# Performance work log

Hardware: AMD Instinct MI355X
Metric: run time of the kernel (lower is better)

## Reference

```python
import jax, jax.numpy as jnp
from jax import lax
import numpy as np

D_MODEL = 1024
BATCH = 4
SEQ = 4096
DEPTH = 4
DEC_BATCH = 8
DEC_SEQ = 8192

N_EVEN = (DEPTH + 1) // 2
N_ODD = DEPTH // 2
NORM_EPS = 1e-6
CHUNK = 64
Q_BLOCK = 128

GLA_HEADS = 4
GLA_DK = D_MODEL // 8
GLA_DV = D_MODEL // 4
GLA_LR = 16
GLA_GATE_NORM = 16.0
GLA_K_TOT = GLA_HEADS * GLA_DK
GLA_V_TOT = GLA_HEADS * GLA_DV

POOL_GROUPS = 4
POOL_WINDOWS = (2, 4, 8, 16)
POOL_DG = D_MODEL // 8
POOL_W = POOL_GROUPS * POOL_DG

MLA_HEADS = 8
MLA_NOPE = D_MODEL // 16
MLA_ROPE = D_MODEL // 32
MLA_DV = D_MODEL // 16
MLA_Q_LORA = 3 * D_MODEL // 8
MLA_KV_LORA = D_MODEL // 4
MLA_W = MLA_HEADS * MLA_DV
ROPE_THETA = 10000.0

ML_HEADS = 4
ML_DH = D_MODEL // 8
ML_W = ML_HEADS * ML_DH

E_SPLITS = (GLA_K_TOT, GLA_K_TOT, GLA_V_TOT, GLA_V_TOT, 2 * GLA_LR, POOL_W, POOL_W)
E_COLS = sum(E_SPLITS)
E_OUT = GLA_V_TOT + POOL_W
O_SPLITS = (MLA_Q_LORA, MLA_KV_LORA, MLA_ROPE, MLA_W, ML_W, ML_W, ML_W, ML_W, 4 * ML_HEADS, ML_W)
O_COLS = sum(O_SPLITS)
O_OUT = MLA_W + ML_W


F32 = jnp.float32


def rmsnorm(x, g):
    xf = x.astype(F32)
    y = xf * lax.rsqrt(jnp.mean(xf * xf, axis=-1, keepdims=True) + NORM_EPS) * g.astype(F32)
    return y.astype(x.dtype)


def head_rmsnorm(o, g):
    y = o * lax.rsqrt(jnp.mean(o * o, axis=-1, keepdims=True) + NORM_EPS) * g.astype(F32)
    B, H, S, d = y.shape
    return y.transpose(0, 2, 1, 3).reshape(B, S, H * d)


def split_cols(z, sizes):
    idx = [int(i) for i in np.cumsum(sizes)[:-1]]
    return jnp.split(z, idx, axis=-1)


def to_heads(t, n_heads):
    B, S, _ = t.shape
    return t.reshape(B, S, n_heads, -1).transpose(0, 2, 1, 3)


def flip_seq(t):
    return jnp.flip(t, axis=2)


def chunk_first(t):
    B, H, S = t.shape[:3]
    t = t.reshape(B, H, S // CHUNK, CHUNK, *t.shape[3:])
    return jnp.moveaxis(t, 2, 0)


def chunk_last(t):
    t = jnp.moveaxis(t, 0, 2)
    B, H, N, L = t.shape[:4]
    return t.reshape(B, H, N * L, *t.shape[4:])


def gla_scan(q, k, v, log_a, inclusive):
    B, H, S, dk = q.shape
    dv = v.shape[-1]
    mask = jnp.tril(jnp.ones((CHUNK, CHUNK), bool), 0 if inclusive else -1)

    def step(state, inp):
        qc, kc, vc, ac = inp
        b = jnp.cumsum(ac, axis=-2)
        b_last = b[..., -1:, :]
        qe = qc * jnp.exp(b)
        a = jnp.einsum('bhid,bhjd->bhij', qe, kc * jnp.exp(-b))
        a = jnp.where(mask, a, 0.0)
        o = jnp.einsum('bhij,bhjv->bhiv', a, vc) + jnp.einsum('bhid,bhdv->bhiv', qe, state)
        state = (jnp.exp(b_last)[..., 0, :, None] * state
                 + jnp.einsum('bhjd,bhjv->bhdv', kc * jnp.exp(b_last - b), vc))
        return state, o

    init = jnp.zeros((B, H, dk, dv), F32)
    _, o = lax.scan(step, init, (chunk_first(q), chunk_first(k), chunk_first(v), chunk_first(log_a)))
    return chunk_last(o)


def mlstm_scan(q, k, v, log_i, log_f, inclusive):
    B, H, S, dk = q.shape
    dv = v.shape[-1]
    mask = jnp.tril(jnp.ones((CHUNK, CHUNK), bool), 0 if inclusive else -1)

    def step(carry, inp):
        C, n, m = carry
        qc, kc, vc, li, lf = inp
        b = jnp.cumsum(lf, axis=-1)
        g = b[..., -1]
        d = jnp.where(mask, b[..., :, None] - b[..., None, :] + li[..., None, :], -jnp.inf)
        inter = b + m[..., None]
        m_t = jnp.maximum(inter, jnp.max(d, axis=-1))
        s = jnp.einsum('bhid,bhjd->bhij', qc, kc) * jnp.exp(d - m_t[..., None])
        e = jnp.exp(inter - m_t)
        num = jnp.einsum('bhij,bhjv->bhiv', s, vc) + e[..., None] * jnp.einsum('bhid,bhdv->bhiv', qc, C)
        den = jnp.sum(s, axis=-1) + e * jnp.einsum('bhid,bhd->bhi', qc, n)
        h = num / jnp.maximum(jnp.abs(den), jnp.exp(-m_t))[..., None]
        lw = g[..., None] - b + li
        m_new = jnp.maximum(g + m, jnp.max(lw, axis=-1))
        wk = jnp.exp(lw - m_new[..., None])
        decay = jnp.exp(g + m - m_new)
        C = decay[..., None, None] * C + jnp.einsum('bhj,bhjd,bhjv->bhdv', wk, kc, vc)
        n = decay[..., None] * n + jnp.einsum('bhj,bhjd->bhd', wk, kc)
        return (C, n, m_new), h

    init = (jnp.zeros((B, H, dk, dv), F32), jnp.zeros((B, H, dk), F32), jnp.zeros((B, H), F32))
    _, h = lax.scan(step, init, (chunk_first(q), chunk_first(k), chunk_first(v),
                                 chunk_first(log_i), chunk_first(log_f)))
    return chunk_last(h)


def multiscale_pool(u, pool_w, pool_scale):
    B, S, _ = u.shape
    ug = u.astype(F32).reshape(B, S, POOL_GROUPS, POOL_DG)
    cs = jnp.concatenate([jnp.zeros_like(ug[:, :1]), jnp.cumsum(ug, axis=1)], axis=1)
    pos = jnp.arange(S)
    outs = []
    for gi, w in enumerate(POOL_WINDOWS):
        lo = jnp.clip(pos - w // 2, 0, S)
        hi = jnp.clip(pos + w // 2, 0, S)
        csg = cs[:, :, gi]
        win_sum = jnp.take(csg, hi, axis=1) - jnp.take(csg, lo, axis=1)
        cnt = (hi - lo).astype(F32)[None, :, None]
        outs.append(win_sum / cnt - ug[:, :, gi])
    pooled = jnp.stack(outs, axis=2)
    mixed = jnp.einsum('bsgc,gcd->bsgd', pooled, pool_w.astype(F32)).reshape(B, S, POOL_W)
    return mixed * pool_scale.astype(F32)


def rope_tables(S):
    inv = ROPE_THETA ** (-jnp.arange(0, MLA_ROPE, 2, dtype=F32) / MLA_ROPE)
    ang = jnp.arange(S, dtype=F32)[:, None] * inv[None, :]
    return jnp.cos(ang), jnp.sin(ang)


def apply_rope(x, cos, sin):
    xf = x.astype(F32)
    x1, x2 = jnp.split(xf, 2, axis=-1)
    return jnp.concatenate([x1 * cos - x2 * sin, x2 * cos + x1 * sin], axis=-1).astype(x.dtype)


def mla_attention(q_nope, q_rope, k_nope, k_rope, v):
    B, S, H, _ = q_nope.shape
    scale = (MLA_NOPE + MLA_ROPE) ** -0.5
    nb = S // Q_BLOCK

    def blocks(t):
        return jnp.moveaxis(t.reshape(B, nb, Q_BLOCK, *t.shape[2:]), 1, 0)

    def attend(qs):
        qn, qr = qs
        s = (jnp.einsum('bqhd,bkhd->bhqk', qn, k_nope, preferred_element_type=F32)
             + jnp.einsum('bqhr,bkr->bhqk', qr, k_rope, preferred_element_type=F32)) * scale
        p = jax.nn.softmax(s, axis=-1)
        return jnp.einsum('bhqk,bkhd->bqhd', p.astype(v.dtype), v)

    o = lax.map(attend, (blocks(q_nope), blocks(q_rope)))
    return jnp.moveaxis(o, 0, 1).reshape(B, S, H * MLA_DV)


def even_layer(h, w_in, a_up, a_bias, gla_norm_g, pool_w, pool_scale, w_out):
    B, S, _ = h.shape
    z = h @ w_in
    q, k, v, gla_gate, a_lr, pool_u, pool_gate = split_cols(z, E_SPLITS)
    q = to_heads(q, GLA_HEADS).astype(F32) * GLA_DK ** -0.5
    k = to_heads(k, GLA_HEADS).astype(F32)
    v = to_heads(v, GLA_HEADS).astype(F32)
    lr_f, lr_b = jnp.split(a_lr, 2, axis=-1)
    log_a_f = jax.nn.log_sigmoid((lr_f @ a_up[0] + a_bias[0]).astype(F32)) / GLA_GATE_NORM
    log_a_b = jax.nn.log_sigmoid((lr_b @ a_up[1] + a_bias[1]).astype(F32)) / GLA_GATE_NORM
    log_a_f = to_heads(log_a_f, GLA_HEADS)
    log_a_b = to_heads(log_a_b, GLA_HEADS)
    o = (gla_scan(q, k, v, log_a_f, True)
         + flip_seq(gla_scan(flip_seq(q), flip_seq(k), flip_seq(v), flip_seq(log_a_b), False)))
    gla_out = head_rmsnorm(o, gla_norm_g).astype(h.dtype) * jax.nn.silu(gla_gate)
    pool_out = multiscale_pool(pool_u, pool_w, pool_scale).astype(h.dtype) * jax.nn.silu(pool_gate)
    return jnp.concatenate([gla_out, pool_out], axis=-1) @ w_out


def odd_layer(h, cos, sin, w_in, q_norm_g, q_up, kv_norm_g, kv_up, if_bias, ml_norm_g, w_out):
    B, S, _ = h.shape
    z = h @ w_in
    cq, ckv, k_rope, mla_gate, mq, mk, mv, mo, mif, ml_gate = split_cols(z, O_SPLITS)
    qh = (rmsnorm(cq, q_norm_g) @ q_up).reshape(B, S, MLA_HEADS, MLA_NOPE + MLA_ROPE)
    q_nope, q_rope = qh[..., :MLA_NOPE], qh[..., MLA_NOPE:]
    kvh = (rmsnorm(ckv, kv_norm_g) @ kv_up).reshape(B, S, MLA_HEADS, MLA_NOPE + MLA_DV)
    k_nope, v_mla = kvh[..., :MLA_NOPE], kvh[..., MLA_NOPE:]
    q_rope = apply_rope(q_rope, cos[:, None, :], sin[:, None, :])
    k_rope = apply_rope(k_rope, cos, sin)
    mla_out = mla_attention(q_nope, q_rope, k_nope, k_rope, v_mla) * jax.nn.silu(mla_gate)
    q = to_heads(mq, ML_HEADS).astype(F32)
    k = to_heads(mk, ML_HEADS).astype(F32) * ML_DH ** -0.5
    v = to_heads(mv, ML_HEADS).astype(F32)
    gates = (mif.astype(F32) + if_bias.astype(F32)).reshape(B, S, 4, ML_HEADS).transpose(2, 0, 3, 1)
    li_f, li_b = gates[0], gates[1]
    lf_f, lf_b = jax.nn.log_sigmoid(gates[2]), jax.nn.log_sigmoid(gates[3])
    hm = (mlstm_scan(q, k, v, li_f, lf_f, True)
          + flip_seq(mlstm_scan(flip_seq(q), flip_seq(k), flip_seq(v), flip_seq(li_b), flip_seq(lf_b), False)))
    ml_out = head_rmsnorm(hm, ml_norm_g) * jax.nn.sigmoid(mo.astype(F32))
    ml_out = ml_out.astype(h.dtype) * jax.nn.silu(ml_gate)
    return jnp.concatenate([mla_out.astype(h.dtype), ml_out], axis=-1) @ w_out


def trunk(x, norm_g, final_norm_g, e_w_in, e_gla_a_up, e_gla_a_bias, e_gla_norm_g, e_pool_w,
          e_pool_scale, e_w_out, o_w_in, o_q_norm_g, o_q_up, o_kv_norm_g, o_kv_up, o_if_bias,
          o_mlstm_norm_g, o_w_out):
    S = x.shape[1]
    cos, sin = rope_tables(S)
    for layer in range(DEPTH):
        h = rmsnorm(x, norm_g[layer])
        i = layer // 2
        if layer % 2 == 0:
            y = even_layer(h, e_w_in[i], e_gla_a_up[i], e_gla_a_bias[i], e_gla_norm_g[i],
                           e_pool_w[i], e_pool_scale[i], e_w_out[i])
        else:
            y = odd_layer(h, cos, sin, o_w_in[i], o_q_norm_g[i], o_q_up[i], o_kv_norm_g[i], o_kv_up[i],
                          o_if_bias[i], o_mlstm_norm_g[i], o_w_out[i])
        x = x + y.astype(x.dtype)
    return rmsnorm(x, final_norm_g)


def setup_inputs(seed: int = 0) -> dict:
    key = jax.random.key(seed)
    ks = jax.random.split(key, 24)
# ... rest of the reference not shown
```

## Files before the change

kernel.hip:

```cpp
#include <hip/hip_runtime.h>
#include <hip/hip_cooperative_groups.h>
#include <cstdio>
namespace cg = cooperative_groups;

#ifndef SINGLE_LAUNCH
#define SINGLE_LAUNCH 1
#endif
#ifndef PHMASK
#define PHMASK 0xFFFF
#endif
#define PH_ON(b) ((PHMASK >> (b)) & 1)
#ifndef PROBE_GEMM
#define PROBE_GEMM 0
#endif
#ifndef PROBE_ATTN
#define PROBE_ATTN 0
#endif
#ifndef PROBE_CHAIN
#define PROBE_CHAIN 0
#endif
#ifndef PROBE_A
#define PROBE_A 0
#endif
#ifndef PROBE_B
#define PROBE_B 0
#endif
#ifndef PROBE_MLCHAIN
#define PROBE_MLCHAIN 0
#endif

typedef unsigned short bf16_t;
typedef __attribute__((ext_vector_type(8))) short bf16x8;
typedef __attribute__((ext_vector_type(4))) float f32x4;
typedef __attribute__((ext_vector_type(4))) unsigned short us4;

constexpr int T_TOK = 81920;
constexpr int T_P = 16384;
constexpr int DM = 1024;
constexpr int NE = 4128, NE_PAD = 4352;
constexpr int NO = 4272, NO_PAD = 4352;
constexpr float EPS = 1e-6f;
constexpr int NPHASE = 26;
constexpr int LDS_BYTES = 72 * 1024;

struct Params {
  const float *x_prompt, *x_sample, *norm_g, *final_norm_g, *e_w_in, *e_a_up, *e_a_bias, *e_gla_norm_g,
      *e_pool_w, *e_pool_scale, *e_w_out, *o_w_in, *o_q_norm_g, *o_q_up, *o_kv_norm_g, *o_kv_up, *o_if_bias,
      *o_ml_norm_g, *o_w_out;
  float* out;
  bf16_t *WinE, *WinO, *WoutE, *WoutO, *QupT, *KVupT, *PoolWT, *AupT;
  int* counters;
  unsigned* bar;
  float* SSQ;
  bf16_t *Qb, *Kt, *VtE, *Gb, *LRb, *PUb, *PGb, *TMP, *QEb, *KdTb;
  float* EB;
  bf16_t *CQb, *CKVb, *KRb, *MGb, *MQb, *MKb, *MKt, *MVt, *MOb, *MLGb, *NUMIf, *NUMIb, *Qa, *KNb, *VtA;
  float *MIF, *EBI, *WKg, *DENI, *DEC;
  int ph_lo, ph_hi;
};

typedef __bf16 hbf2 __attribute__((ext_vector_type(2)));
typedef float hf2 __attribute__((ext_vector_type(2)));
__device__ __forceinline__ bf16_t f2bf(float f) {
  __bf16 b = (__bf16)f;
  return __builtin_bit_cast(bf16_t, b);
}
__device__ __forceinline__ unsigned pk2bf(float a, float b) {
  hf2 v = {a, b};
  hbf2 r = __builtin_convertvector(v, hbf2);
  return __builtin_bit_cast(unsigned, r);
}
__device__ __forceinline__ float bf2f(bf16_t b) { return __uint_as_float(((unsigned)b) << 16); }
__device__ __forceinline__ f32x4 mfma16(bf16x8 a, bf16x8 b, f32x4 c) {
  return __builtin_amdgcn_mfma_f32_16x16x32_bf16(a, b, c, 0, 0, 0);
}
__device__ __forceinline__ float logsigmoidf_(float x) { return fminf(x, 0.f) - log1pf(__expf(-fabsf(x))); }
__device__ __forceinline__ float siluf_(float x) { return x / (1.f + __expf(-x)); }
__device__ __forceinline__ float sigmoidf_(float x) { return 1.f / (1.f + __expf(-x)); }
__device__ __forceinline__ int otid() { int t = threadIdx.x; asm volatile("" : "+v"(t)); return t; }
__device__ __forceinline__ float bperm(int srclane, float v) { return __int_as_float(__builtin_amdgcn_ds_bpermute(srclane << 2, __float_as_int(v))); }
__device__ __forceinline__ float sxor(float v, int m, int lane) { return bperm(lane ^ m, v); }
typedef unsigned u32x2_t __attribute__((ext_vector_type(2)));
__device__ __forceinline__ float rowmax4(float v) {
  u32x2_t r = __builtin_amdgcn_permlane16_swap(__float_as_uint(v), __float_as_uint(v), false, false);
  v = fmaxf(__uint_as_float(r[0]), __uint_as_float(r[1]));
  r = __builtin_amdgcn_permlane32_swap(__float_as_uint(v), __float_as_uint(v), false, false);
  return fmaxf(__uint_as_float(r[0]), __uint_as_float(r[1]));
}
__device__ __forceinline__ bf16x8 zero8() { bf16x8 z = {0, 0, 0, 0, 0, 0, 0, 0}; return z; }
__device__ __forceinline__ f32x4 zero4() { f32x4 z = {0.f, 0.f, 0.f, 0.f}; return z; }

__device__ __forceinline__ int seq_pos(int tok) { return tok < T_P ? (tok & 4095) : ((tok - T_P) & 8191); }
__device__ __forceinline__ const float* xrow(const float* xa, const float* xb, int tok) {
  return tok < T_P ? xa + (long)tok * DM : xb + (long)(tok - T_P) * DM;
}


#define XB_TMO      128
#define XB_XCNT(j)  (256  + 64 * (j))
#define XB_XSUB(j)  (1280 + 64 * (j))
#define XB_XGEN(j)  (2304 + 64 * (j))
#define XB_TOP      3328
#define XB_TOPGEN   3392
#define XCD_BAR_WORDS 3456
#define XB_SPIN_CAP (1u << 22)
#define LAS __attribute__((address_space(3)))
__device__ __forceinline__ unsigned xb_ld(unsigned* p) { return __hip_atomic_load(p, __ATOMIC_RELAXED, __HIP_MEMORY_SCOPE_AGENT); }
__device__ __forceinline__ unsigned xb_add(unsigned* p, unsigned v) { return __hip_atomic_fetch_add(p, v, __ATOMIC_RELAXED, __HIP_MEMORY_SCOPE_AGENT); }
__device__ __forceinline__ unsigned xb_xcc_id() { return (unsigned)__builtin_amdgcn_s_getreg((3 << 11) | 20) & 0xFu; }
#define XB_SPIN(cond, bar) do { unsigned _sp = 0; while (cond) { __builtin_amdgcn_s_sleep(1); \
    if ((++_sp & 255u) == 0u) { if (xb_ld(&(bar)[XB_TMO])) break; if (_sp > XB_SPIN_CAP) { atomicAdd(&(bar)[XB_TMO], 1u); break; } } } } while (0)
struct XcdBarrier { unsigned* bar; unsigned x; volatile LAS unsigned* st; };
__device__ __forceinline__ XcdBarrier xcd_barrier_post(unsigned* bar, volatile LAS unsigned* st) {
  XcdBarrier b; b.bar = bar; b.x = xb_xcc_id(); b.st = st;
  if (threadIdx.x == 0) (void)xb_add(&bar[XB_XCNT(b.x)], 1u);
  return b;
}
__device__ __forceinline__ void xcd_barrier_complete(unsigned* bar, unsigned x, unsigned& nloc, unsigned& nx) {
  const unsigned G = gridDim.x * gridDim.y * gridDim.z;
  unsigned sum, cnt, mine, sp = 0u;
  for (;;) {
    sum = 0u; cnt = 0u; mine = 0u;
#pragma unroll
    for (unsigned j = 0; j < 16; ++j) { const unsigned cc = xb_ld(&bar[XB_XCNT(j)]); sum += cc; cnt += (cc > 0u) ? 1u : 0u; mine = (j == x) ? cc : mine; }
    if (sum == G) break;
    __builtin_amdgcn_s_sleep(1);
    if ((++sp & 255u) == 0u) { if (xb_ld(&bar[XB_TMO])) break; if (sp > XB_SPIN_CAP) { atomicAdd(&bar[XB_TMO], 1u); break; } }
  }
  nloc = mine > 0u ? mine : 1u; nx = cnt > 0u ? cnt : 1u;
}
__device__ __forceinline__ void xcd_barrier(const XcdBarrier& b) {
  asm volatile("s_waitcnt vmcnt(0)" ::: "memory");
  __syncthreads();
  if (threadIdx.x == 0) {
    unsigned* bar = b.bar;
    __builtin_amdgcn_s_waitcnt(0);
    unsigned nloc = b.st[0], nx = b.st[1];
    if (nloc == 0u) { xcd_barrier_complete(bar, b.x, nloc, nx); b.st[0] = nloc; b.st[1] = nx; }
    const unsigned old = xb_add(&bar[XB_XSUB(b.x)], 1u);
    const unsigned gen = old / nloc;
    if (old + 1u == (gen + 1u) * nloc) {
      __builtin_amdgcn_fence(__ATOMIC_RELEASE, "agent");
      asm volatile("s_waitcnt vmcnt(0)" ::: "memory");
      const unsigned og = xb_add(&bar[XB_TOP], 1u);
      const unsigned tg = og / nx;
      if (og + 1u == (tg + 1u) * nx) xb_add(&bar[XB_TOPGEN], 1u);
      else XB_SPIN(xb_ld(&bar[XB_TOPGEN]) == tg, bar);
      __builtin_amdgcn_fence(__ATOMIC_ACQUIRE, "agent");
      xb_add(&bar[XB_XGEN(b.x)], 1u);
      asm volatile("s_waitcnt vmcnt(0)" ::: "memory");
    } else {
      XB_SPIN(xb_ld(&bar[XB_XGEN(b.x)]) == gen, bar);
      __builtin_amdgcn_fence(__ATOMIC_ACQUIRE, "agent");
      asm volatile("s_waitcnt vmcnt(0)" ::: "memory");
    }
  }
  __syncthreads();
}

__device__ __forceinline__ int colmap(int mode, int n) {
  if (mode == 1) {
    if (n < 512) return 2208 + n;
    if (n < 1024) return 1696 + (n - 512);
    if (n < 1408) return n - 1024;
    if (n < 1664) return 384 + (n - 1408);
    if (n < 2176) return 672 + (n - 1664);
    if (n < 2688) return 1184 + (n - 2176);
    if (n < 3200) return 1696 + (n - 2688);
    if (n < 3712) return 2720 + (n - 3200);
    if (n < 4224) return 3248 + (n - 3712);
    if (n < 4256) return 640 + (n - 4224);
    return 3232 + (n - 4256);
  }
  if (mode == 2) {
    if (n < 512) return (n >> 6) * 96 + (n & 63);
    const int r = n - 512;
    return (r >> 5) * 96 + 64 + (r & 31);
  }
  if (mode == 3) {
    if (n < 512) return (n >> 6) * 128 + (n & 63);
    const int r = n - 512;
    return (r >> 6) * 128 + 64 + (r & 63);
  }
  return n;
}

__device__ void prep_weight(const float* __restrict__ W, int K, int N, int Npad, const float* __restrict__ gsc,
                            bf16_t* __restrict__ out, char* smem, int mode = 0, int Nsrc_ = 0) {
  const int Nsrc = Nsrc_ ? Nsrc_ : N;
  const int tid = otid();
  float* sT = (float*)smem;
  const int tn = Npad >> 6, tk = K >> 6;
  for (int tile = blockIdx.x; tile < tn * tk; tile += gridDim.x) {
    const int n0 = (tile / tk) << 6, k0 = (tile % tk) << 6;
    __syncthreads();
#pragma unroll 4
    for (int i = 0; i < 16; ++i) {
      const int idx = tid + 256 * i;
      const int kk = idx >> 6, nn = idx & 63;
      float v = 0.f;
      if (n0 + nn < N) {
        v = W[(size_t)(k0 + kk) * Nsrc + colmap(mode, n0 + nn)];
        if (gsc) v *= gsc[k0 + kk];
      }
      sT[nn * 65 + kk] = v;
    }
    __syncthreads();
#pragma unroll 4
    for (int i = 0; i < 16; ++i) {
      const int idx = tid + 256 * i;
      const int nn = idx >> 6, kk = idx & 63;
      out[(size_t)(n0 + nn) * K + k0 + kk] = f2bf(sT[nn * 65 + kk]);
    }
  }
}

__device__ void phase_prep(const Params& p, char* smem) {
  long gtid = (long)blockIdx.x * 256 + otid();
  long gsize = (long)gridDim.x * 256;
  for (int l = 0; l < 2; ++l) {
    prep_weight(p.e_w_in + (long)l * DM * NE, DM, NE, NE_PAD, p.norm_g + (2 * l) * DM, p.WinE + (long)l * NE_PAD * DM, smem);
    prep_weight(p.o_w_in + (long)l * DM * 3760, DM, NO, NO_PAD, p.norm_g + (2 * l + 1) * DM, p.WinO + (long)l * NO_PAD * DM, smem, 1, 3760);
    prep_weight(p.e_w_out + (long)l * 1536 * DM, 1536, DM, DM, nullptr, p.WoutE + (long)l * DM * 1536, smem);
    prep_weight(p.o_w_out + (long)l * 1024 * DM, 1024, DM, DM, nullptr, p.WoutO + (long)l * DM * 1024, smem);
    prep_weight(p.o_q_up + (long)l * 384 * 768, 384, 768, 768, p.o_q_norm_g + l * 384, p.QupT + (long)l * 768 * 384, smem, 2);
    prep_weight(p.o_kv_up + (long)l * 256 * 1024, 256, 1024, 1024, p.o_kv_norm_g + l * 256, p.KVupT + (long)l * 1024 * 256, smem, 3);
    for (int gi = 0; gi < 4; ++gi)
      prep_weight(p.e_pool_w + (long)(l * 4 + gi) * 128 * 128, 128, 128, 128, nullptr, p.PoolWT + (long)(l * 4 + gi) * 128 * 128, smem);
    for (long idx = gtid; idx < 2 * 512 * 32; idx += gsize) {
      int r = (int)(idx & 31);
      int d = (int)((idx >> 5) & 511);
      int dir = (int)(idx >> 14);
      float v = (r < 16) ? p.e_a_up[((long)(l * 2 + dir) * 16 + r) * 512 + d] : 0.f;
      p.AupT[((long)(l * 2 + dir) * 512 + d) * 32 + r] = f2bf(v);
    }
  }
  if (gtid < 32) p.counters[gtid] = 0;
  {
    const int tid_ = otid();
    const int lane = tid_ & 63, w = tid_ >> 6;
    for (int tok = blockIdx.x * 4 + w; tok < T_TOK; tok += gridDim.x * 4) {
      const float* xp = xrow(p.x_prompt, p.x_sample, tok) + 16 * lane;
      float ssv = 0.f;
      unsigned pk[8];
#pragma unroll
      for (int i = 0; i < 4; ++i) {
        const f32x4 v = *(const f32x4*)(xp + 4 * i);
        ssv += v[0] * v[0] + v[1] * v[1] + v[2] * v[2] + v[3] * v[3];
        pk[2 * i] = pk2bf(v[0], v[1]);
        pk[2 * i + 1] = pk2bf(v[2], v[3]);
      }
      uint4 o0, o1;
      o0.x = pk[0]; o0.y = pk[1]; o0.z = pk[2]; o0.w = pk[3];
      o1.x = pk[4]; o1.y = pk[5]; o1.z = pk[6]; o1.w = pk[7];
      *(uint4*)(p.TMP + (size_t)tok * DM + 16 * lane) = o0;
// ... 31 lines not shown
    bf16x8 ra0[2], ra1[2];
    bf16x8 rb0[NI / 2], rb1[NI / 2];
    const unsigned boff = (unsigned)(tid >> 2) * K + 8 * (tid & 3);
    const bf16_t* bbase = Bt + (size_t)n0 * K;
#define G_LOAD(RA, RB, KT)                                                                          \
  {                                                                                                 \
    const int k0_ = (KT) * 32;                                                                      \
    const bf16_t* base_;                                                                            \
    int ld_;                                                                                        \
    if (k0_ < K1) { base_ = A1 + (size_t)m0 * ld1 + k0_; ld_ = ld1; }                               \
    else { base_ = A2 + (size_t)m0 * ld2 + (k0_ - K1); ld_ = ld2; }                                 \
    _Pragma("unroll") for (int i = 0; i < 2; ++i)                                                   \
      RA[i] = *(const bf16x8*)(base_ + (unsigned)((tid >> 2) + 64 * i) * ld_ + 8 * (tid & 3));      \
    _Pragma("unroll") for (int i = 0; i < NI / 2; ++i)                                              \
      RB[i] = *(const bf16x8*)(bbase + k0_ + boff + (unsigned)(64 * i) * K);                        \
  }
#define G_STORE(RA, RB, BUF)                                                                        \
  {                                                                                                 \
    bf16_t* sA_ = sbase + (BUF) * G_BUF;                                                            \
    bf16_t* sB_ = sA_ + 128 * G_LD;                                                                 \
    _Pragma("unroll") for (int i = 0; i < 2; ++i) {                                                 \
      bf16x8 v = RA[i];                                                                             \
      if constexpr (AMODE == 2) {                                                                   \
        _Pragma("unroll") for (int e = 0; e < 8; ++e) {                                             \
          float f = bf2f((bf16_t)v[e]);                                                             \
          ss[i] += f * f;                                                                           \
        }                                                                                           \
      }                                                                                             \
      *(bf16x8*)(sA_ + ((tid >> 2) + 64 * i) * G_LD + 8 * (tid & 3)) = v;                           \
    }                                                                                               \
    _Pragma("unroll") for (int i = 0; i < NI / 2; ++i)                                              \
      *(bf16x8*)(sB_ + ((tid >> 2) + 64 * i) * G_LD + 8 * (tid & 3)) = RB[i];                       \
  }
#define G_COMPUTE(BUF)                                                                              \
  {                                                                                                 \
    const bf16_t* sA_ = sbase + (BUF) * G_BUF;                                                      \
    const bf16_t* sB_ = sA_ + 128 * G_LD;                                                           \
    bf16x8 af[4];                                                                                   \
    _Pragma("unroll") for (int mi = 0; mi < 4; ++mi)                                                \
      af[mi] = *(const bf16x8*)(sA_ + (wm * 64 + mi * 16 + c) * G_LD + g * 8);                      \
    bf16x8 bq[2];                                                                                   \
    bq[0] = *(const bf16x8*)(sB_ + (wn * (16 * NI) + c) * G_LD + g * 8);                            \
    _Pragma("unroll") for (int ni = 0; ni < NI; ++ni) {                                             \
      if (ni + 1 < NI)                                                                              \
        bq[(ni + 1) & 1] = *(const bf16x8*)(sB_ + (wn * (16 * NI) + (ni + 1) * 16 + c) * G_LD + g * 8); \
      _Pragma("unroll") for (int mi = 0; mi < 4; ++mi) acc[mi][ni] = mfma16(af[mi], bq[ni & 1], acc[mi][ni]); \
    }                                                                                               \
  }
    __syncthreads();
    if constexpr (AMODE == 3) {
      if (tid < 128) {
        const f32x4 p0 = *(const f32x4*)(ssq + (size_t)(m0 + tid) * 8);
        const f32x4 p1 = *(const f32x4*)(ssq + (size_t)(m0 + tid) * 8 + 4);
        const float sv = (p0[0] + p0[1]) + (p0[2] + p0[3]) + (p1[0] + p1[1]) + (p1[2] + p1[3]);
        sR[tid] = rsqrtf(sv * (1.f / 1024.f) + EPS);
      }
    }
    G_LOAD(ra0, rb0, 0)
    G_LOAD(ra1, rb1, 1)
    G_STORE(ra0, rb0, 0)
    __syncthreads();
    for (int kt = 0; kt < nk; kt += 2) {
      G_LOAD(ra0, rb0, min(kt + 2, nk - 1))
      G_COMPUTE(0)
      G_STORE(ra1, rb1, 1)
      __syncthreads();
      G_LOAD(ra1, rb1, min(kt + 3, nk - 1))
      G_COMPUTE(1)
      if (kt + 2 < nk) G_STORE(ra0, rb0, 0)
      __syncthreads();
    }
    if constexpr (AMODE == 2) {
#pragma unroll
      for (int i = 0; i < 2; ++i) {
        float sv = ss[i];
        sv += sxor(sv, 1, lane); sv += sxor(sv, 2, lane);
        if ((tid & 3) == 0) sR[(tid >> 2) + 64 * i] = rsqrtf(sv / (float)K + EPS);
      }
      __syncthreads();
    }
    if constexpr (Epi::staged) {
      bf16_t* sT = sbase;
      const float esc = epi.scale();
      const bool tr = epi.transposed(n0);
      if (tr) {
#pragma unroll
        for (int mi = 0; mi < 4; ++mi) {
          const int row = wm * 64 + mi * 16 + 4 * g;
          const float r0 = sR[row] * esc, r1 = sR[row + 1] * esc, r2 = sR[row + 2] * esc, r3 = sR[row + 3] * esc;
#pragma unroll
          for (int ni = 0; ni < NI; ++ni) {
            uint2 o;
            o.x = pk2bf(acc[mi][ni][0] * r0, acc[mi][ni][1] * r1);
            o.y = pk2bf(acc[mi][ni][2] * r2, acc[mi][ni][3] * r3);
            *(uint2*)(sT + (wn * (16 * NI) + ni * 16 + c) * 136 + row) = o;
          }
        }
      } else {
#pragma unroll
        for (int mi = 0; mi < 4; ++mi) {
          const int row = wm * 64 + mi * 16 + 4 * g;
          const float r0 = sR[row] * esc, r1 = sR[row + 1] * esc, r2 = sR[row + 2] * esc, r3 = sR[row + 3] * esc;
#pragma unroll
          for (int ni = 0; ni < NI; ++ni) {
            bf16_t* d = sT + row * (BN + 8) + wn * (16 * NI) + ni * 16 + c;
            d[0] = f2bf(acc[mi][ni][0] * r0);
            d[BN + 8] = f2bf(acc[mi][ni][1] * r1);
            d[2 * (BN + 8)] = f2bf(acc[mi][ni][2] * r2);
            d[3 * (BN + 8)] = f2bf(acc[mi][ni][3] * r3);
          }
        }
      }
      epi.template direct<NI>(m0, n0, wm, wn, g, c, acc, sR);
      __syncthreads();
      if (tr) {
#pragma unroll 4
        for (int i = 0; i < 2 * NI; ++i) {
          const int id = tid + 256 * i;
          const int col = id >> 4, rc = id & 15;
          bf16x8 v = *(const bf16x8*)(sT + col * 136 + 8 * rc);
          epi.store_t(m0 + 8 * rc, n0 + col, v);
        }
      } else {
#pragma unroll 4
        for (int i = 0; i < 2 * NI; ++i) {
          const int id = tid + 256 * i;
          const int row = id / (4 * NI), cc = id % (4 * NI);
          const bf16_t* sp = sT + row * (BN + 8) + 8 * cc;
          bf16x8 v = *(const bf16x8*)sp;
          epi.store_n(m0 + row, n0 + 8 * cc, v, sp);
        }
      }
    } else {
      float* sF = (float*)smem;
#pragma unroll 1
      for (int half = 0; half < 2; ++half) {
        if (half) __syncthreads();
        if (wm == half) {
#pragma unroll
          for (int mi = 0; mi < 4; ++mi)
#pragma unroll
            for (int ni = 0; ni < NI; ++ni)
#pragma unroll
              for (int j = 0; j < 4; ++j) sF[(mi * 16 + 4 * g + j) * 260 + wn * (16 * NI) + ni * 16 + c] = acc[mi][ni][j];
        }
        __syncthreads();
#pragma unroll 4
        for (int i = 0; i < 16; ++i) {
          const int row = w * 16 + i;
          const int tok = m0 + half * 64 + row;
          const int col = n0 + 4 * lane;
          const f32x4 a = *(const f32x4*)(sF + row * 260 + 4 * lane);
          const f32x4 xo = *(const f32x4*)(xrow(epi.xa, epi.xb, tok) + col);
          f32x4 xn;
          xn[0] = xo[0] + a[0]; xn[1] = xo[1] + a[1]; xn[2] = xo[2] + a[2]; xn[3] = xo[3] + a[3];
          float sv = xn[0] * xn[0] + xn[1] * xn[1] + xn[2] * xn[2] + xn[3] * xn[3];
#pragma unroll
          for (int d = 1; d < 64; d <<= 1) sv += sxor(sv, d, lane);
          if (!epi.dry) {
            *(f32x4*)(epi.out + (size_t)tok * DM + col) = xn;
            if (epi.hb) {
              uint2 o;
              o.x = pk2bf(xn[0], xn[1]);
              o.y = pk2bf(xn[2], xn[3]);
              *(uint2*)(epi.hb + (size_t)tok * DM + col) = o;
            }
            if (lane == 0) epi.ssq[(size_t)tok * 8 + (n0 >> 8)] = sv;
          }
        }
      }
    }
  }
#undef G_LOAD
#undef G_STORE
#undef G_COMPUTE
}

__device__ __forceinline__ void rope_cs(int pos, int i, float& co, float& si) {
  float inv = exp2f(-(float)i * (13.287712379549449f / 16.f));
  float ang = (float)pos * inv;
  float n = rintf(ang * 0.15915494309189535f);
  float r = fmaf(-n, 6.28125f, ang);
  r = fmaf(-n, 0.0019353071795864769f, r);
  float rf = r * 0.15915494309189535f;
  si = __builtin_amdgcn_sinf(rf);
  co = __builtin_amdgcn_cosf(rf);
}

__device__ __forceinline__ void rope_chunk(int pos, int i0, bf16x8 x1, bf16x8 x2, bf16x8& o1, bf16x8& o2) {
#pragma unroll
  for (int e = 0; e < 8; ++e) {
    float co, si;
    rope_cs(pos, i0 + e, co, si);
    float a = bf2f((bf16_t)x1[e]), b = bf2f((bf16_t)x2[e]);
    o1[e] = (short)f2bf(a * co - b * si);
    o2[e] = (short)f2bf(b * co + a * si);
  }
}

struct EpiEvenIn {
  static constexpr bool staged = true;
  bf16_t *Qb, *Kt, *VtE, *Gb, *LRb, *PUb, *PGb;
  __device__ float scale() const { return 1.f; }
  __device__ bool transposed(int n0) const { return n0 >= 512 && n0 < 2048; }
  template <int NI> __device__ void direct(int m0, int n0, int wm, int wn, int g, int c, f32x4 (&acc)[4][NI], const float* sR) const {}
  __device__ void store_t(int tok8, int col, bf16x8 v) const {
    if (col < 1024) *(bf16x8*)(Kt + (size_t)(col - 512) * T_TOK + tok8) = v;
    else *(bf16x8*)(VtE + (size_t)(col - 1024) * T_TOK + tok8) = v;
  }
  __device__ void store_n(int tok, int col, bf16x8 v, const bf16_t* sp) const {
    bf16_t* d;
    if (col < 512) d = Qb + (size_t)tok * 512 + col;
    else if (col < 3072) d = Gb + (size_t)tok * 1024 + (col - 2048);
    else if (col < 3104) d = LRb + (size_t)tok * 32 + (col - 3072);
    else if (col < 3616) d = PUb + (size_t)tok * 512 + (col - 3104);
    else if (col < 4128) d = PGb + (size_t)tok * 512 + (col - 3616);
    else return;
    *(bf16x8*)d = v;
  }
};

struct EpiOddIn {
  static constexpr bool staged = true;
  bf16_t *CQb, *CKVb, *KRb, *MGb, *MQb, *MKb, *MKt, *MVt, *MOb, *MLGb;
  float* MIF;
  __device__ float scale() const { return 1.f; }
  __device__ bool transposed(int n0) const { return n0 < 1024; }
  template <int NI> __device__ void direct(int m0, int n0, int wm, int wn, int g, int c, f32x4 (&acc)[4][NI], const float* sR) const {
    if (n0 == 4096 && wn == 1) {
#pragma unroll
      for (int mi = 0; mi < 4; ++mi)
#pragma unroll
        for (int j = 0; j < 4; ++j) {
          const int row = wm * 64 + mi * 16 + 4 * g + j;
          MIF[(size_t)(m0 + row) * 16 + c] = acc[mi][2][j] * sR[row];
        }
    }
  }
  __device__ void store_t(int tok8, int col, bf16x8 v) const {
    if (col < 512) *(bf16x8*)(MVt + (size_t)col * T_TOK + tok8) = v;
    else *(bf16x8*)(MKt + (size_t)(col - 512) * T_TOK + tok8) = v;
  }
  __device__ void store_n(int tok, int col, bf16x8 v, const bf16_t* sp) const {
    bf16_t* d;
    if (col < 1408) d = CQb + (size_t)tok * 384 + (col - 1024);
    else if (col < 1664) d = CKVb + (size_t)tok * 256 + (col - 1408);
    else if (col < 2176) d = MGb + (size_t)tok * 512 + (col - 1664);
    else if (col < 2688) d = MQb + (size_t)tok * 512 + (col - 2176);
    else if (col < 3200) d = MKb + (size_t)tok * 512 + (col - 2688);
    else if (col < 3712) d = MOb + (size_t)tok * 512 + (col - 3200);
    else if (col < 4224) d = MLGb + (size_t)tok * 512 + (col - 3712);
    else if (col < 4240) {
      bf16x8 x2 = *(const bf16x8*)(sp + 16);
      bf16x8 o1, o2;
      rope_chunk(seq_pos(tok), col - 4224, v, x2, o1, o2);
      *(bf16x8*)(KRb + (size_t)tok * 32 + (col - 4224)) = o1;
      *(bf16x8*)(KRb + (size_t)tok * 32 + 16 + (col - 4224)) = o2;
      return;
    } else return;
    *(bf16x8*)d = v;
  }
};

struct EpiQUp {
  static constexpr bool staged = true;
  bf16_t* Qa;
  __device__ float scale() const { return 0.10206207261596575f * 1.4426950408889634f; }
  __device__ bool transposed(int n0) const { return false; }
  template <int NI> __device__ void direct(int m0, int n0, int wm, int wn, int g, int c, f32x4 (&acc)[4][NI], const float* sR) const {}
  __device__ void store_t(int tok8, int col, bf16x8 v) const {}
  __device__ void store_n(int tok, int col, bf16x8 v, const bf16_t* sp) const {
    if (col < 512) {
      *(bf16x8*)(Qa + (size_t)tok * 768 + (col >> 6) * 96 + (col & 63)) = v;
    } else {
      const int r = col - 512, head = r >> 5, rr = r & 31;
      if (rr < 16) {
        bf16x8 x2 = *(const bf16x8*)(sp + 16);
        bf16x8 o1, o2;
        rope_chunk(seq_pos(tok), rr, v, x2, o1, o2);
        *(bf16x8*)(Qa + (size_t)tok * 768 + head * 96 + 64 + rr) = o1;
        *(bf16x8*)(Qa + (size_t)tok * 768 + head * 96 + 80 + rr) = o2;
      }
    }
  }
};

struct EpiKVUp {
  static constexpr bool staged = true;
  bf16_t *KNb, *VtA;
  __device__ float scale() const { return 1.f; }
  __device__ bool transposed(int n0) const { return n0 >= 512; }
  template <int NI> __device__ void direct(int m0, int n0, int wm, int wn, int g, int c, f32x4 (&acc)[4][NI], const float* sR) const {}
  __device__ void store_t(int tok8, int col, bf16x8 v) const { *(bf16x8*)(VtA + (size_t)(col - 512) * T_TOK + tok8) = v; }
  __device__ void store_n(int tok, int col, bf16x8 v, const bf16_t* sp) const { *(bf16x8*)(KNb + (size_t)tok * 512 + col) = v; }
};

struct EpiOut {
  static constexpr bool staged = false;
  const float *xa, *xb;
  float* out;
  bool dry;
  bf16_t* hb;
  float* ssq;
};

__device__ __forceinline__ float scan16(float v, int c, int lane) {
  float t;
  t = bperm(lane - 1, v); if (c >= 1) v += t;
  t = bperm(lane - 2, v); if (c >= 2) v += t;
  t = bperm(lane - 4, v); if (c >= 4) v += t;
  t = bperm(lane - 8, v); if (c >= 8) v += t;
  return v;
}

__device__ __forceinline__ float logsig_fast(float x) { return fminf(x, 0.f) - __logf(1.f + __expf(-fabsf(x))); }

__device__ void gla_intra_item(const Params& p, int li, int item, char* smem, bool dry = false) {
  const int tid = otid(), lane = tid & 63, w = tid >> 6, c = lane & 15, g = lane >> 4;
  const int ci = item >> 2, h = item & 3;
  const int tokc = ci * 64;
  const float qscale = 0.08838834764831845f;
  bf16_t* sQe = (bf16_t*)smem;
  bf16_t* sKd = sQe + 64 * 136;
  bf16_t* sA = sKd + 64 * 136;
  us4 q4[2][4];
  bf16_t kk[2][4][4];
#pragma unroll
  for (int dt = 0; dt < 2; ++dt)
#pragma unroll
    for (int tt = 0; tt < 4; ++tt) {
      q4[dt][tt] = *(const us4*)(p.Qb + (size_t)(tokc + 16 * tt + c) * 512 + h * 128 + 32 * w + 16 * dt + 4 * g);
#pragma unroll
      for (int j = 0; j < 4; ++j)
        kk[dt][tt][j] = p.Kt[(size_t)(h * 128 + 32 * w + 16 * dt + 4 * g + j) * T_TOK + tokc + 16 * tt + c];
    }
  __syncthreads();
#pragma unroll
  for (int dir = 0; dir < 2; ++dir) {
    bf16_t* QEd = (dir || dry) ? p.QEb : p.Qb;
    bf16_t* KdTd = (dir || dry) ? p.KdTb : p.Kt;
    bf16x8 aup[2];
    float bias[2][4];
#pragma unroll
    for (int dt = 0; dt < 2; ++dt) {
      aup[dt] = zero8();
      if (g < 2) aup[dt] = *(const bf16x8*)(p.AupT + ((size_t)(li * 2 + dir) * 512 + h * 128 + 32 * w + 16 * dt + c) * 32 + 8 * g);
#pragma unroll
      for (int j = 0; j < 4; ++j) bias[dt][j] = p.e_a_bias[(li * 2 + dir) * 512 + h * 128 + 32 * w + 16 * dt + 4 * g + j];
    }
    f32x4 la[2][4];
#pragma unroll
    for (int tt = 0; tt < 4; ++tt) {
      bf16x8 lrf = zero8();
      if (g < 2) lrf = *(const bf16x8*)(p.LRb + (size_t)(tokc + 16 * tt + c) * 32 + dir * 16 + 8 * g);
#pragma unroll
      for (int dt = 0; dt < 2; ++dt) la[dt][tt] = mfma16(aup[dt], lrf, zero4());
    }
#pragma unroll
    for (int dt = 0; dt < 2; ++dt)
#pragma unroll
      for (int tt = 0; tt < 4; ++tt)
#pragma unroll
        for (int j = 0; j < 4; ++j) la[dt][tt][j] = logsig_fast(la[dt][tt][j] + bias[dt][j]) * (1.f / 16.f);
    f32x4 P[2][4];
    float tot[2][4];
#pragma unroll
    for (int dt = 0; dt < 2; ++dt)
#pragma unroll
      for (int j = 0; j < 4; ++j) {
        float carry = 0.f;
#pragma unroll
        for (int tt = 0; tt < 4; ++tt) {
          float v = scan16(la[dt][tt][j], c, lane) + carry;
          P[dt][tt][j] = v;
// ... 477 lines not shown
    const long kb = tok0 + (KT) * 64;                                                               \
    rk0 = *(const bf16x8*)(p.KNb + (kb + (tid >> 3)) * 512 + head * 64 + 8 * (tid & 7));            \
    rk1 = *(const bf16x8*)(p.KNb + (kb + 32 + (tid >> 3)) * 512 + head * 64 + 8 * (tid & 7));       \
    rkr = *(const bf16x8*)(p.KRb + (kb + (tid >> 2)) * 32 + 8 * (tid & 3));                          \
    rv0 = *(const bf16x8*)(p.VtA + (long)(head * 64 + (tid >> 3)) * T_TOK + kb + 8 * (tid & 7));     \
    rv1 = *(const bf16x8*)(p.VtA + (long)(head * 64 + 32 + (tid >> 3)) * T_TOK + kb + 8 * (tid & 7)); \
  }
__device__ void attn_item(const Params& p, int item, char* smem, bool dry = false) {
  const int tid = otid(), lane = tid & 63, w = tid >> 6, c = lane & 15, g = lane >> 4;
  int s, head, qb;
  {
    const int x = item / 320, t = item % 320;
    if (t < 256) { const int pair = x + 8 * (t >> 5); qb = t & 31; s = 4 + (pair >> 3); head = pair & 7; }
    else { const int t2 = t - 256; const int pair = x + 8 * (t2 >> 4); qb = t2 & 15; s = pair >> 3; head = pair & 7; }
  }
  const int tok0 = s < 4 ? s * 4096 : T_P + (s - 4) * 8192;
  const int len = s < 4 ? 4096 : 8192;
  const int nkv = len / 64;
  bf16_t* sK = (bf16_t*)smem;
  bf16_t* sVt = sK + 64 * 104;
  const int qrow0 = tok0 + qb * 256 + 64 * w;
  bf16_t* sQr = sVt + 64 * 72;
  bf16x8 qf[4][2];
#pragma unroll
  for (int nt = 0; nt < 4; ++nt) {
#pragma unroll
    for (int ks = 0; ks < 2; ++ks)
      qf[nt][ks] = *(const bf16x8*)(p.Qa + (long)(qrow0 + 16 * nt + c) * 768 + head * 96 + 32 * ks + 8 * g);
    bf16x8 qr = *(const bf16x8*)(p.Qa + (long)(qrow0 + 16 * nt + c) * 768 + head * 96 + 64 + 8 * g);
    *(bf16x8*)(sQr + ((w * 4 + nt) * 64 + lane) * 8) = qr;
  }
  f32x4 ot[4][4];
#pragma unroll
  for (int vt = 0; vt < 4; ++vt)
#pragma unroll
    for (int nt = 0; nt < 4; ++nt) ot[vt][nt] = zero4();
  float mrun[4] = {-1e30f, -1e30f, -1e30f, -1e30f}, lrun[4] = {0.f, 0.f, 0.f, 0.f};
  bf16x8 rk0, rk1, rkr, rv0, rv1;
  ATTN_GLOAD(0)
  for (int kt = 0; kt < nkv; ++kt) {
    __syncthreads();
    *(bf16x8*)(sK + (tid >> 3) * 104 + 8 * (tid & 7)) = rk0;
    *(bf16x8*)(sK + (32 + (tid >> 3)) * 104 + 8 * (tid & 7)) = rk1;
    *(bf16x8*)(sK + (tid >> 2) * 104 + 64 + 8 * (tid & 3)) = rkr;
    *(bf16x8*)(sVt + (tid >> 3) * 72 + 8 * (tid & 7)) = rv0;
    *(bf16x8*)(sVt + (32 + (tid >> 3)) * 72 + 8 * (tid & 7)) = rv1;
    __syncthreads();
    if (kt + 1 < nkv) ATTN_GLOAD(kt + 1)
#pragma unroll 1
    for (int half = 0; half < 2; ++half) {
      f32x4 st[2][4];
#pragma unroll
      for (int k4 = 0; k4 < 2; ++k4)
#pragma unroll
        for (int nt = 0; nt < 4; ++nt) st[k4][nt] = zero4();
#pragma unroll
      for (int ks = 0; ks < 2; ++ks)
#pragma unroll
        for (int k4 = 0; k4 < 2; ++k4) {
          bf16x8 kf = *(const bf16x8*)(sK + (32 * half + 16 * k4 + c) * 104 + 32 * ks + 8 * g);
#pragma unroll
          for (int nt = 0; nt < 4; ++nt) st[k4][nt] = mfma16(kf, qf[nt][ks], st[k4][nt]);
        }
      {
        bf16x8 kr0 = *(const bf16x8*)(sK + (32 * half + c) * 104 + 64 + 8 * g);
        bf16x8 kr1 = *(const bf16x8*)(sK + (32 * half + 16 + c) * 104 + 64 + 8 * g);
#pragma unroll
        for (int nt = 0; nt < 4; ++nt) {
          bf16x8 qr = *(const bf16x8*)(sQr + ((w * 4 + nt) * 64 + lane) * 8);
          st[0][nt] = mfma16(kr0, qr, st[0][nt]);
          st[1][nt] = mfma16(kr1, qr, st[1][nt]);
        }
      }
      __builtin_amdgcn_sched_barrier(0);
      bf16x8 pb[4];
#pragma unroll
      for (int nt = 0; nt < 4; ++nt) {
        float mx = -1e30f;
#pragma unroll
        for (int k4 = 0; k4 < 2; ++k4)
#pragma unroll
          for (int j = 0; j < 4; ++j) mx = fmaxf(mx, st[k4][nt][j]);
        mx = rowmax4(mx);
        const float mn = fmaxf(mrun[nt], mx);
        const float alpha = __builtin_amdgcn_exp2f(mrun[nt] - mn);
        mrun[nt] = mn;
        float psum = 0.f;
#pragma unroll
        for (int k4 = 0; k4 < 2; ++k4)
#pragma unroll
          for (int j = 0; j < 4; ++j) {
            float pv = __builtin_amdgcn_exp2f(st[k4][nt][j] - mn);
            st[k4][nt][j] = pv;
            psum += pv;
          }
        lrun[nt] = lrun[nt] * alpha + psum;
#pragma unroll
        for (int vt = 0; vt < 4; ++vt) ot[vt][nt] = ot[vt][nt] * alpha;
        typedef __attribute__((ext_vector_type(4))) unsigned u32x4;
        u32x4 pk;
        pk[0] = pk2bf(st[0][nt][0], st[0][nt][1]);
        pk[1] = pk2bf(st[0][nt][2], st[0][nt][3]);
        pk[2] = pk2bf(st[1][nt][0], st[1][nt][1]);
        pk[3] = pk2bf(st[1][nt][2], st[1][nt][3]);
        pb[nt] = __builtin_bit_cast(bf16x8, pk);
      }
      __builtin_amdgcn_sched_barrier(0);
#pragma unroll
      for (int vt = 0; vt < 4; ++vt) {
        us4 lo = *(const us4*)(sVt + (16 * vt + c) * 72 + 32 * half + 4 * g);
        us4 hi = *(const us4*)(sVt + (16 * vt + c) * 72 + 32 * half + 16 + 4 * g);
        bf16x8 av;
#pragma unroll
        for (int e = 0; e < 4; ++e) { av[e] = (short)lo[e]; av[4 + e] = (short)hi[e]; }
#pragma unroll
        for (int nt = 0; nt < 4; ++nt) ot[vt][nt] = mfma16(av, pb[nt], ot[vt][nt]);
      }
    }
  }
#pragma unroll
  for (int nt = 0; nt < 4; ++nt) {
    float lt = lrun[nt];
    lt += sxor(lt, 16, lane);
    lt += sxor(lt, 32, lane);
    const float inv = 1.f / lt;
    const long tok = qrow0 + 16 * nt + c;
#pragma unroll
    for (int vt = 0; vt < 4; ++vt) {
      bf16_t* gp = p.MGb + tok * 512 + head * 64 + 16 * vt + 4 * g;
      us4 gt = *(const us4*)gp;
      us4 o;
#pragma unroll
      for (int j = 0; j < 4; ++j) o[j] = f2bf(ot[vt][nt][j] * inv * siluf_(bf2f(gt[j])));
      if (!dry) *(us4*)gp = o;
    }
  }
}

__device__ void phase_gla_combine(const Params& p, int li, bool dry = false) {
  const int tid_ = otid(); const int lane = tid_ & 63, w = tid_ >> 6;
  for (int tok = blockIdx.x * 4 + w; tok < T_TOK; tok += gridDim.x * 4) {
    const bf16_t* tp = p.TMP + (long)tok * 1024 + 16 * lane;
    bf16_t* gp = p.Gb + (long)tok * 1024 + 16 * lane;
    bf16x8 o0 = *(const bf16x8*)tp, o1 = *(const bf16x8*)(tp + 8);
    bf16x8 g0 = *(const bf16x8*)gp, g1 = *(const bf16x8*)(gp + 8);
    float ov[16], gv[16];
#pragma unroll
    for (int e = 0; e < 8; ++e) {
      ov[e] = bf2f((bf16_t)o0[e]); ov[8 + e] = bf2f((bf16_t)o1[e]);
      gv[e] = bf2f((bf16_t)g0[e]); gv[8 + e] = bf2f((bf16_t)g1[e]);
    }
    float ss = 0.f;
#pragma unroll
    for (int e = 0; e < 16; ++e) ss += ov[e] * ov[e];
    ss += sxor(ss, 1, lane); ss += sxor(ss, 2, lane); ss += sxor(ss, 4, lane); ss += sxor(ss, 8, lane);
    const float rs = rsqrtf(ss * (1.f / 256.f) + EPS);
    const float* ng = p.e_gla_norm_g + li * 256 + ((16 * lane) & 255);
    bf16x8 r0, r1;
#pragma unroll
    for (int e = 0; e < 8; ++e) {
      r0[e] = (short)f2bf(ov[e] * rs * ng[e] * siluf_(gv[e]));
      r1[e] = (short)f2bf(ov[8 + e] * rs * ng[8 + e] * siluf_(gv[8 + e]));
    }
    if (!dry) { *(bf16x8*)gp = r0;
    *(bf16x8*)(gp + 8) = r1; }
  }
}

__device__ void phase_ml_combine(const Params& p, int li, bool dry = false) {
  const int tid_ = otid(); const int lane = tid_ & 63, w = tid_ >> 6;
  for (int tok = blockIdx.x * 4 + w; tok < T_TOK; tok += gridDim.x * 4) {
    const long off = (long)tok * 512 + 8 * lane;
    bf16x8 hv = *(const bf16x8*)(p.NUMIf + off);
    bf16x8 hb = *(const bf16x8*)(p.NUMIb + off);
    bf16x8 mo = *(const bf16x8*)(p.MOb + off);
    bf16x8 mg = *(const bf16x8*)(p.MLGb + off);
    float hf[8];
    float ss = 0.f;
#pragma unroll
    for (int e = 0; e < 8; ++e) { hf[e] = bf2f((bf16_t)hv[e]) + bf2f((bf16_t)hb[e]); ss += hf[e] * hf[e]; }
    ss += sxor(ss, 1, lane); ss += sxor(ss, 2, lane); ss += sxor(ss, 4, lane); ss += sxor(ss, 8, lane);
// ... 213 lines not shown
```

Before: 15.86 ms.

## Drop duplicate mLSTM key columns from odd input projection; skip unneeded softmax rescales

The odd-layer input projection previously computed the mLSTM key block twice (once for transposed storage and once row-major). It now computes it once and has the epilogue write both layouts in two staging passes, shrinking the GEMM's output width and remapping the column layout. The MLA attention inner loop now rescales the running max, sum and accumulators only when a wave-wide ballot shows some row's max increased. This skips the exp and multiplies in the common case but adds a branch and an extra LDS staging pass for the dual-layout tile.

```diff
diff --git a/kernel.hip b/kernel.hip
--- a/kernel.hip
+++ b/kernel.hip
@@ -38,7 +38,7 @@
 constexpr int T_P = 16384;
 constexpr int DM = 1024;
 constexpr int NE = 4128, NE_PAD = 4352;
-constexpr int NO = 4272, NO_PAD = 4352;
+constexpr int NO = 3760, NO_PAD = 3840;
 constexpr float EPS = 1e-6f;
 constexpr int NPHASE = 26;
 constexpr int LDS_BYTES = 72 * 1024;
@@ -166,11 +166,10 @@
     if (n < 1664) return 384 + (n - 1408);
     if (n < 2176) return 672 + (n - 1664);
     if (n < 2688) return 1184 + (n - 2176);
-    if (n < 3200) return 1696 + (n - 2688);
-    if (n < 3712) return 2720 + (n - 3200);
-    if (n < 4224) return 3248 + (n - 3712);
-    if (n < 4256) return 640 + (n - 4224);
-    return 3232 + (n - 4256);
+    if (n < 3200) return 2720 + (n - 2688);
+    if (n < 3712) return 3248 + (n - 3200);
+    if (n < 3744) return 640 + (n - 3712);
+    return 3232 + (n - 3744);
   }
   if (mode == 2) {
     if (n < 512) return (n >> 6) * 96 + (n & 63);
@@ -368,7 +367,11 @@
     if constexpr (Epi::staged) {
       bf16_t* sT = sbase;
       const float esc = epi.scale();
-      const bool tr = epi.transposed(n0);
+      const bool both = epi.both(n0);
+#pragma unroll 1
+      for (int pass = 0; pass < (both ? 2 : 1); ++pass) {
+      const bool tr = both ? (pass == 1) : epi.transposed(n0);
+      if (pass) __syncthreads();
       if (tr) {
 #pragma unroll
         for (int mi = 0; mi < 4; ++mi) {
@@ -397,7 +400,7 @@
           }
         }
       }
-      epi.template direct<NI>(m0, n0, wm, wn, g, c, acc, sR);
+      if (pass == 0) epi.template direct<NI>(m0, n0, wm, wn, g, c, acc, sR);
       __syncthreads();
       if (tr) {
 #pragma unroll 4
@@ -417,6 +420,7 @@
           epi.store_n(m0 + row, n0 + 8 * cc, v, sp);
         }
       }
+      }
     } else {
       float* sF = (float*)smem;
 #pragma unroll 1
@@ -489,6 +493,7 @@
   bf16_t *Qb, *Kt, *VtE, *Gb, *LRb, *PUb, *PGb;
   __device__ float scale() const { return 1.f; }
   __device__ bool transposed(int n0) const { return n0 >= 512 && n0 < 2048; }
+  __device__ bool both(int n0) const { return false; }
   template <int NI> __device__ void direct(int m0, int n0, int wm, int wn, int g, int c, f32x4 (&acc)[4][NI], const float* sR) const {}
   __device__ void store_t(int tok8, int col, bf16x8 v) const {
     if (col < 1024) *(bf16x8*)(Kt + (size_t)(col - 512) * T_TOK + tok8) = v;
@@ -511,9 +516,10 @@
   bf16_t *CQb, *CKVb, *KRb, *MGb, *MQb, *MKb, *MKt, *MVt, *MOb, *MLGb;
   float* MIF;
   __device__ float scale() const { return 1.f; }
-  __device__ bool transposed(int n0) const { return n0 < 1024; }
+  __device__ bool transposed(int n0) const { return n0 < 512; }
+  __device__ bool both(int n0) const { return n0 >= 512 && n0 < 1024; }
   template <int NI> __device__ void direct(int m0, int n0, int wm, int wn, int g, int c, f32x4 (&acc)[4][NI], const float* sR) const {
-    if (n0 == 4096 && wn == 1) {
+    if (n0 == 3584 && wn == 1) {
 #pragma unroll
       for (int mi = 0; mi < 4; ++mi)
 #pragma unroll
@@ -529,19 +535,19 @@
   }
   __device__ void store_n(int tok, int col, bf16x8 v, const bf16_t* sp) const {
     bf16_t* d;
-    if (col < 1408) d = CQb + (size_t)tok * 384 + (col - 1024);
+    if (col < 1024) d = MKb + (size_t)tok * 512 + (col - 512);
+    else if (col < 1408) d = CQb + (size_t)tok * 384 + (col - 1024);
     else if (col < 1664) d = CKVb + (size_t)tok * 256 + (col - 1408);
     else if (col < 2176) d = MGb + (size_t)tok * 512 + (col - 1664);
     else if (col < 2688) d = MQb + (size_t)tok * 512 + (col - 2176);
-    else if (col < 3200) d = MKb + (size_t)tok * 512 + (col - 2688);
-    else if (col < 3712) d = MOb + (size_t)tok * 512 + (col - 3200);
-    else if (col < 4224) d = MLGb + (size_t)tok * 512 + (col - 3712);
-    else if (col < 4240) {
+    else if (col < 3200) d = MOb + (size_t)tok * 512 + (col - 2688);
+    else if (col < 3712) d = MLGb + (size_t)tok * 512 + (col - 3200);
+    else if (col < 3728) {
       bf16x8 x2 = *(const bf16x8*)(sp + 16);
       bf16x8 o1, o2;
-      rope_chunk(seq_pos(tok), col - 4224, v, x2, o1, o2);
-      *(bf16x8*)(KRb + (size_t)tok * 32 + (col - 4224)) = o1;
-      *(bf16x8*)(KRb + (size_t)tok * 32 + 16 + (col - 4224)) = o2;
+      rope_chunk(seq_pos(tok), col - 3712, v, x2, o1, o2);
+      *(bf16x8*)(KRb + (size_t)tok * 32 + (col - 3712)) = o1;
+      *(bf16x8*)(KRb + (size_t)tok * 32 + 16 + (col - 3712)) = o2;
       return;
     } else return;
     *(bf16x8*)d = v;
@@ -553,6 +559,7 @@
   bf16_t* Qa;
   __device__ float scale() const { return 0.10206207261596575f * 1.4426950408889634f; }
   __device__ bool transposed(int n0) const { return false; }
+  __device__ bool both(int n0) const { return false; }
   template <int NI> __device__ void direct(int m0, int n0, int wm, int wn, int g, int c, f32x4 (&acc)[4][NI], const float* sR) const {}
   __device__ void store_t(int tok8, int col, bf16x8 v) const {}
   __device__ void store_n(int tok, int col, bf16x8 v, const bf16_t* sp) const {
@@ -576,6 +583,7 @@
   bf16_t *KNb, *VtA;
   __device__ float scale() const { return 1.f; }
   __device__ bool transposed(int n0) const { return n0 >= 512; }
+  __device__ bool both(int n0) const { return false; }
   template <int NI> __device__ void direct(int m0, int n0, int wm, int wn, int g, int c, f32x4 (&acc)[4][NI], const float* sR) const {}
   __device__ void store_t(int tok8, int col, bf16x8 v) const { *(bf16x8*)(VtA + (size_t)(col - 512) * T_TOK + tok8) = v; }
   __device__ void store_n(int tok, int col, bf16x8 v, const bf16_t* sp) const { *(bf16x8*)(KNb + (size_t)tok * 512 + col) = v; }
@@ -1219,9 +1227,15 @@
 #pragma unroll
           for (int j = 0; j < 4; ++j) mx = fmaxf(mx, st[k4][nt][j]);
         mx = rowmax4(mx);
-        const float mn = fmaxf(mrun[nt], mx);
-        const float alpha = __builtin_amdgcn_exp2f(mrun[nt] - mn);
-        mrun[nt] = mn;
+        if (__builtin_amdgcn_ballot_w64(mx > mrun[nt]) != 0ull) {
+          const float mn0 = fmaxf(mrun[nt], mx);
+          const float alpha = __builtin_amdgcn_exp2f(mrun[nt] - mn0);
+          mrun[nt] = mn0;
+          lrun[nt] *= alpha;
+#pragma unroll
+          for (int vt = 0; vt < 4; ++vt) ot[vt][nt] = ot[vt][nt] * alpha;
+        }
+        const float mn = mrun[nt];
         float psum = 0.f;
 #pragma unroll
         for (int k4 = 0; k4 < 2; ++k4)
@@ -1231,9 +1245,7 @@
             st[k4][nt][j] = pv;
             psum += pv;
           }
-        lrun[nt] = lrun[nt] * alpha + psum;
-#pragma unroll
-        for (int vt = 0; vt < 4; ++vt) ot[vt][nt] = ot[vt][nt] * alpha;
+        lrun[nt] += psum;
         typedef __attribute__((ext_vector_type(4))) unsigned u32x4;
         u32x4 pk;
         pk[0] = pk2bf(st[0][nt][0], st[0][nt][1]);
```

New measurement: 15.45 ms. 2.6% less time.
